# Kernel tuning notes

Measured on AMD Instinct MI355X. Metric: run time of the kernel, lower is better.

The kernel has to match this reference:

```python
import jax, jax.numpy as jnp
from jax import lax

D_MODEL = 1024
BATCH = 16
SEQ = 256
DEPTH = 2
DEC_BATCH = 4
DEC_SEQ = 4096
PAST_LEN = 256

GRID_W = 64
Q_BLOCK = 128
ROPE_THETA = 10000.0
RMS_EPS = 1e-6
NEG_INF = -1e30
MLA_HEADS = 8
MLA_Q_LORA = 256
MLA_KV_LORA = 256
MLA_NOPE_DIM = 64
MLA_ROPE_DIM = 32
MLA_V_DIM = 64
MLA_QK_DIM = MLA_NOPE_DIM + MLA_ROPE_DIM
MLA_SCALE = MLA_QK_DIM ** -0.5
NA_HEADS = 8
NA_HEAD_DIM = 64
NA_WIN_H = 8
NA_WIN_W = 16
NA_SCALE = NA_HEAD_DIM ** -0.5
W_IN_A = MLA_Q_LORA + MLA_KV_LORA + MLA_ROPE_DIM + 3 * NA_HEADS * NA_HEAD_DIM
W_OUT_A = MLA_HEADS * MLA_V_DIM + NA_HEADS * NA_HEAD_DIM
GQA_HEADS = 8
GQA_KV_HEADS = 2
GQA_HEAD_DIM = 128
GQA_SCALE = GQA_HEAD_DIM ** -0.5
W_IN_C = (GQA_HEADS + 2 * GQA_KV_HEADS) * GQA_HEAD_DIM
W_OUT_C = GQA_HEADS * GQA_HEAD_DIM
D_FF = -(-8 * D_MODEL // (3 * 256)) * 256
N_EVEN = (DEPTH + 1) // 2
N_ODD = DEPTH // 2


def rms_norm(x, g):
    xf = x.astype(jnp.float32)
    y = xf * lax.rsqrt(jnp.mean(xf * xf, axis=-1, keepdims=True) + RMS_EPS)
    return (y * g.astype(jnp.float32)).astype(x.dtype)


def ada_modulation(cond, w_mod, b_mod):
    m = jax.nn.silu(cond) @ w_mod + b_mod
    return jnp.split(m, 6, axis=-1)


def modulate(h, shift, scale):
    return h * (1.0 + scale) + shift


def axial_rope_tables(n_tokens, rot_dim):
    t = jnp.arange(n_tokens)
    row = (t // GRID_W).astype(jnp.float32)
    col = (t % GRID_W).astype(jnp.float32)
    axis_dim = rot_dim // 2
    inv_freq = ROPE_THETA ** (-jnp.arange(0, axis_dim, 2, dtype=jnp.float32) / axis_dim)
    ang = jnp.concatenate([row[:, None] * inv_freq, col[:, None] * inv_freq], axis=-1)
    return jnp.cos(ang), jnp.sin(ang)


def apply_rope(x, cos, sin):
    half = x.shape[-1] // 2
    xf = x.astype(jnp.float32)
    x1, x2 = xf[..., :half], xf[..., half:]
    c = cos[None, :, None, :]
    s = sin[None, :, None, :]
    return jnp.concatenate([x1 * c - x2 * s, x1 * s + x2 * c], axis=-1).astype(x.dtype)


def attend_blocked(q, k, v, scale):
    b, t, h, dq = q.shape
    hk, dv = k.shape[2], v.shape[-1]
    g = h // hk
    nb = t // Q_BLOCK
    qb = q.reshape(b, nb, Q_BLOCK, hk, g, dq).transpose(1, 0, 2, 3, 4, 5)

    def block(qi):
        s = jnp.einsum('bqkgd,bskd->bkgqs', qi, k).astype(jnp.float32) * scale
        p = jax.nn.softmax(s, axis=-1).astype(v.dtype)
        return jnp.einsum('bkgqs,bskd->bqkgd', p, v)

    o = lax.map(block, qb)
    return o.transpose(1, 0, 2, 3, 4, 5).reshape(b, t, h, dv)


def neighbourhood_attention(q, k, v, k_ctx, v_ctx, rpb):
    b, t, h, d = q.shape
    n_rows = t // GRID_W
    wh = min(NA_WIN_H, n_rows)
    qg = q.reshape(b, n_rows, GRID_W, h, d).transpose(1, 0, 2, 3, 4)
    kg = k.reshape(b, n_rows, GRID_W, h, d)
    vg = v.reshape(b, n_rows, GRID_W, h, d)
    rows = jnp.arange(n_rows)
    row_start = jnp.clip(rows - wh // 2, 0, n_rows - wh)
    cols = jnp.arange(GRID_W)
    col_start = jnp.clip(cols - NA_WIN_W // 2, 0, GRID_W - NA_WIN_W)
    col_mask = (cols[None, :] >= col_start[:, None]) & (cols[None, :] < col_start[:, None] + NA_WIN_W)
    dc_idx = jnp.clip(cols[None, :] - cols[:, None] + NA_WIN_W - 1, 0, 2 * NA_WIN_W - 2)

    def one_row(args):
        q_r, r, rs = args
        k_band = lax.dynamic_slice_in_dim(kg, rs, wh, axis=1)
        v_band = lax.dynamic_slice_in_dim(vg, rs, wh, axis=1)
        dr_idx = rs + jnp.arange(wh) - r + NA_WIN_H - 1
        bias = rpb[:, dr_idx][:, :, dc_idx]
        s_band = jnp.einsum('bqhd,bikhd->bhqik', q_r, k_band).astype(jnp.float32) * NA_SCALE
        s_band = s_band + bias.transpose(0, 2, 1, 3)[None].astype(jnp.float32)
        s_band = jnp.where(col_mask[:, None, :], s_band, NEG_INF)
        s_band = s_band.reshape(b, h, GRID_W, wh * GRID_W)
        s_ctx = jnp.einsum('bqhd,bchd->bhqc', q_r, k_ctx).astype(jnp.float32) * NA_SCALE
        p = jax.nn.softmax(jnp.concatenate([s_band, s_ctx], axis=-1), axis=-1).astype(v.dtype)
        p_band = p[..., :wh * GRID_W].reshape(b, h, GRID_W, wh, GRID_W)
        p_ctx = p[..., wh * GRID_W:]
        return (jnp.einsum('bhqik,bikhd->bqhd', p_band, v_band)
                + jnp.einsum('bhqc,bchd->bqhd', p_ctx, v_ctx))

    o = lax.map(one_row, (qg, rows, row_start))
    return o.transpose(1, 0, 2, 3, 4).reshape(b, t, h, d)


def even_project(h, w_in, q_norm, w_uq, kv_norm, w_ukv):
    b, L, _ = h.shape
    p = h @ w_in
    i0 = MLA_Q_LORA
    i1 = i0 + MLA_KV_LORA
    i2 = i1 + MLA_ROPE_DIM
    na_w = NA_HEADS * NA_HEAD_DIM
    cq, ckv, krope, nq, nk, nv = jnp.split(p, [i0, i1, i2, i2 + na_w, i2 + 2 * na_w], axis=-1)
    q = (rms_norm(cq, q_norm) @ w_uq).reshape(b, L, MLA_HEADS, MLA_QK_DIM)
    ckv = rms_norm(ckv, kv_norm)
    shp = (b, L, NA_HEADS, NA_HEAD_DIM)
    return q, ckv, krope, nq.reshape(shp), nk.reshape(shp), nv.reshape(shp)


def mla_expand(ckv, w_ukv, k_rope):
    b, L, _ = ckv.shape
    kv = (ckv @ w_ukv).reshape(b, L, MLA_HEADS, MLA_NOPE_DIM + MLA_V_DIM)
    k_nope, v = kv[..., :MLA_NOPE_DIM], kv[..., MLA_NOPE_DIM:]
    k_r = jnp.broadcast_to(k_rope[:, :, None, :], (b, L, MLA_HEADS, MLA_ROPE_DIM))
    return jnp.concatenate([k_nope, k_r], axis=-1), v


def even_mixer_context(h, w_in, q_norm, w_uq, kv_norm, w_ukv, w_out):
    b, L, _ = h.shape
    q, ckv, krope, nq, nk, nv = even_project(h, w_in, q_norm, w_uq, kv_norm, w_ukv)
    k, v = mla_expand(ckv, w_ukv, krope)
    a_mla = attend_blocked(q, k, v, MLA_SCALE)
    a_na = attend_blocked(nq, nk, nv, NA_SCALE)
    out = jnp.concatenate([a_mla.reshape(b, L, -1), a_na.reshape(b, L, -1)], axis=-1) @ w_out
    return out, ckv, krope, nk, nv


def even_mixer_latent(h, c_ckv, c_krope, c_nk, c_nv, w_in, q_norm, w_uq, kv_norm, w_ukv, rpb, w_out,
                      cos, sin):
    b, L, _ = h.shape
    q, ckv, krope, nq, nk, nv = even_project(h, w_in, q_norm, w_uq, kv_norm, w_ukv)
    q = jnp.concatenate([q[..., :MLA_NOPE_DIM], apply_rope(q[..., MLA_NOPE_DIM:], cos, sin)], axis=-1)
    krope = apply_rope(krope[:, :, None, :], cos, sin)[:, :, 0, :]
    k_lat, v_lat = mla_expand(ckv, w_ukv, krope)
    k_ctx, v_ctx = mla_expand(c_ckv, w_ukv, c_krope)
    a_mla = attend_blocked(q, jnp.concatenate([k_lat, k_ctx], axis=1),
                           jnp.concatenate([v_lat, v_ctx], axis=1), MLA_SCALE)
    a_na = neighbourhood_attention(nq, nk, nv, c_nk, c_nv, rpb)
    return jnp.concatenate([a_mla.reshape(b, L, -1), a_na.reshape(b, L, -1)], axis=-1) @ w_out


def odd_project(h, w_in, q_norm, k_norm):
    b, L, _ = h.shape
    p = h @ w_in
    q, k, v = jnp.split(p, [GQA_HEADS * GQA_HEAD_DIM, (GQA_HEADS + GQA_KV_HEADS) * GQA_HEAD_DIM], axis=-1)
    q = rms_norm(q.reshape(b, L, GQA_HEADS, GQA_HEAD_DIM), q_norm)
    k = rms_norm(k.reshape(b, L, GQA_KV_HEADS, GQA_HEAD_DIM), k_norm)
    v = v.reshape(b, L, GQA_KV_HEADS, GQA_HEAD_DIM)
    return q, k, v


def odd_mixer_context(h, w_in, q_norm, k_norm, w_out):
    b, L, _ = h.shape
    q, k, v = odd_project(h, w_in, q_norm, k_norm)
    out = attend_blocked(q, k, v, GQA_SCALE).reshape(b, L, -1) @ w_out
    return out, k, v


def odd_mixer_latent(h, c_k, c_v, w_in, q_norm, k_norm, w_out, cos, sin):
    b, L, _ = h.shape
    q, k, v = odd_project(h, w_in, q_norm, k_norm)
    q = apply_rope(q, cos, sin)
    k = apply_rope(k, cos, sin)
    o = attend_blocked(q, jnp.concatenate([k, c_k], axis=1), jnp.concatenate([v, c_v], axis=1), GQA_SCALE)
    return o.reshape(b, L, -1) @ w_out


def swiglu(h, w_in, w_out):
    gate, up = jnp.split(h @ w_in, 2, axis=-1)
    return (jax.nn.silu(gate) * up) @ w_out


def setup_inputs(seed: int = 0) -> dict:
    key = jax.random.key(seed)
    ks = iter(jax.random.split(key, 40))

    def nrm(shape, scale=1.0):
        return jax.random.normal(next(ks), shape, jnp.float32) * scale

    def gain(shape):
        return 1.0 + nrm(shape, 0.05)

    d = D_MODEL
    return {
        "x_prompt": nrm((BATCH, SEQ, d)),
        "x_sample": nrm((DEC_BATCH, DEC_SEQ, d)),
        "cache_mla_ckv": nrm((DEC_BATCH, N_EVEN, PAST_LEN, MLA_KV_LORA)),
        "cache_mla_krope": nrm((DEC_BATCH, N_EVEN, PAST_LEN, MLA_ROPE_DIM)),
        "cache_na_k": nrm((DEC_BATCH, N_EVEN, PAST_LEN, NA_HEADS, NA_HEAD_DIM)),
        "cache_na_v": nrm((DEC_BATCH, N_EVEN, PAST_LEN, NA_HEADS, NA_HEAD_DIM)),
        "cache_gqa_k": nrm((DEC_BATCH, N_ODD, PAST_LEN, GQA_KV_HEADS, GQA_HEAD_DIM)),
        "cache_gqa_v": nrm((DEC_BATCH, N_ODD, PAST_LEN, GQA_KV_HEADS, GQA_HEAD_DIM)),
        "c": nrm((DEC_BATCH, d)),
        "c_ctx": nrm((d,)),
        "w_mod": nrm((DEPTH, d, 6 * d), 0.5 * d ** -0.5),
        "b_mod": nrm((DEPTH, 6 * d), 0.02),
        "norm_mix": gain((DEPTH, d)),
        "norm_ffn": gain((DEPTH, d)),
        "norm_final": gain((d,)),
        "w_in_a": nrm((N_EVEN, d, W_IN_A), d ** -0.5),
        "mla_q_norm": gain((N_EVEN, MLA_Q_LORA)),
        "mla_w_uq": nrm((N_EVEN, MLA_Q_LORA, MLA_HEADS * MLA_QK_DIM), MLA_Q_LORA ** -0.5),
        "mla_kv_norm": gain((N_EVEN, MLA_KV_LORA)),
        "mla_w_ukv": nrm((N_EVEN, MLA_KV_LORA, MLA_HEADS * (MLA_NOPE_DIM + MLA_V_DIM)), MLA_KV_LORA ** -0.5),
        "na_rpb": nrm((N_EVEN, NA_HEADS, 2 * NA_WIN_H - 1, 2 * NA_WIN_W - 1), 0.5),
        "w_out_a": nrm((N_EVEN, W_OUT_A, d), W_OUT_A ** -0.5),
        "w_in_c": nrm((N_ODD, d, W_IN_C), d ** -0.5),
        "gqa_q_norm": gain((N_ODD, GQA_HEAD_DIM)),
        "gqa_k_norm": gain((N_ODD, GQA_HEAD_DIM)),
        "w_out_c": nrm((N_ODD, W_OUT_C, d), W_OUT_C ** -0.5),
        "w_ffn_in": nrm((DEPTH, d, 2 * D_FF), d ** -0.5),
        "w_ffn_out": nrm((DEPTH, D_FF, d), D_FF ** -0.5),
    }


def reference(x_prompt, x_sample, cache_mla_ckv, cache_mla_krope, cache_na_k, cache_na_v, cache_gqa_k,
              cache_gqa_v, c, c_ctx, w_mod, b_mod, norm_mix, norm_ffn, norm_final, w_in_a, mla_q_norm,
              mla_w_uq, mla_kv_norm, mla_w_ukv, na_rpb, w_out_a, w_in_c, gqa_q_norm, gqa_k_norm, w_out_c,
              w_ffn_in, w_ffn_out):
    xp = x_prompt
    xs = x_sample
    n_lat = x_sample.shape[1]
    cos_m, sin_m = axial_rope_tables(n_lat, MLA_ROPE_DIM)
# ... rest of the reference not shown
```

## Files before the change

kernel.hip:

```cpp
#include <hip/hip_runtime.h>
#include <hip/hip_cooperative_groups.h>
#include <cstdint>
#include <cstdio>
namespace cg = cooperative_groups;

#define LAS __attribute__((address_space(3)))
typedef unsigned short bf16_t;
typedef short bf16x8 __attribute__((ext_vector_type(8)));
typedef short s16x4 __attribute__((ext_vector_type(4)));
typedef float f32x4 __attribute__((ext_vector_type(4)));
typedef float f32x16 __attribute__((ext_vector_type(16)));
typedef unsigned u32x4 __attribute__((ext_vector_type(4)));
typedef unsigned u32x2 __attribute__((ext_vector_type(2)));
typedef float f32x2_t __attribute__((ext_vector_type(2)));
typedef __bf16 bf16x2_t __attribute__((ext_vector_type(2)));

__device__ __forceinline__ unsigned cvtpk(float lo, float hi) { f32x2_t v = {lo, hi}; bf16x2_t b = __builtin_convertvector(v, bf16x2_t); return __builtin_bit_cast(unsigned, b); }
__device__ __forceinline__ float bf_lo(unsigned u) { return __uint_as_float(u << 16); }
__device__ __forceinline__ float bf_hi(unsigned u) { return __uint_as_float(u & 0xffff0000u); }
__device__ __forceinline__ int lane_now() { int r; asm volatile("v_mbcnt_lo_u32_b32 %0, -1, 0\n\tv_mbcnt_hi_u32_b32 %0, -1, %0" : "=v"(r)); return r; }
__device__ __forceinline__ float wave_sum(float v, int lane) {
#pragma unroll
    for (int o = 32; o >= 1; o >>= 1) v += __builtin_bit_cast(float, __builtin_amdgcn_ds_bpermute((lane ^ o) << 2, __builtin_bit_cast(int, v)));
    return v;
// ... 95 lines not shown
    return;
#endif
    if (!S.next(0, cur)) return;
    f32x4 acc[2][2][4][2];
#pragma unroll
    for (int a = 0; a < 2; ++a)
#pragma unroll
        for (int b = 0; b < 2; ++b)
#pragma unroll
            for (int m = 0; m < 4; ++m)
#pragma unroll
                for (int n = 0; n < 2; ++n) acc[a][b][m][n] = (f32x4){0.f, 0.f, 0.f, 0.f};
    bf16x8 At[4][2], B0[2][2], B1[2][2];
    const char* cA = (const char*)g.A + (size_t)cur.pm * tA + (size_t)cur.k0 * 2; const char* cB = (const char*)g.Bt + (size_t)cur.pn * tB + (size_t)cur.k0 * 2;
    PG8_STAGE(PG8_SB(0, 0), cB, voffB); PG8_STAGE(PG8_SB(0, 1), cB + hB, voffB); PG8_STAGE(PG8_SA(0, 0), cA, voffA); PG8_STAGE(PG8_SA(0, 1), cA + hA, voffA);
    if (wr == 1) PG8_BAR;
    PG8_WAIT_V(2); PG8_BAR;
    PG8_STAGE(PG8_SB(1, 0), cB + kstep, voffB); PG8_STAGE(PG8_SA(1, 0), cA + kstep, voffA); PG8_STAGE(PG8_SB(1, 1), cB + hB + kstep, voffB);
    PG8_WAIT_V(6); PG8_BAR;
    for (;;) {
        const bool has_next = S.next(ui + 1, nxt);
        const char* nA = has_next ? (const char*)g.A + (size_t)nxt.pm * tA + (size_t)nxt.k0 * 2 : cA; const char* nB = has_next ? (const char*)g.Bt + (size_t)nxt.pn * tB + (size_t)nxt.k0 * 2 : cB;
        const int nt = cur.nt;
#pragma unroll 1
        for (int t = 0; t < nt; t += 2) {
            const bool last = (t == nt - 2);
            const char* a1 = cA + (size_t)(t + 1) * kstep;
            const char* a2 = last ? nA : cA + (size_t)(t + 2) * kstep; const char* b2 = last ? nB : cB + (size_t)(t + 2) * kstep;
            const char* a3 = a2 + kstep; const char* b3 = b2 + kstep;
            PG8_LDB(B0, 0, 0); PG8_LDB(B1, 0, 1); PG8_SCHED; PG8_LDA(At, 0, 0); PG8_STAGE(PG8_SA(1, 1), a1 + hA, voffA);
            PG8_WAIT_V(8); PG8_WAIT_L(0); PG8_BAR; PG8_MMA(0, 0, At, B0); PG8_MMA(0, 1, At, B1); PG8_BAR; PG8_SCHED;
            PG8_LDA(At, 0, 1); PG8_STAGE(PG8_SB(0, 0), b2, voffB); PG8_STAGE(PG8_SB(0, 1), b2 + hB, voffB); PG8_STAGE(PG8_SA(0, 0), a2, voffA);
            PG8_WAIT_V(8); PG8_WAIT_L(0); PG8_BAR; PG8_MMA(1, 0, At, B0); PG8_MMA(1, 1, At, B1); PG8_BAR; PG8_SCHED;
            PG8_LDB(B0, 1, 0); PG8_LDB(B1, 1, 1); PG8_SCHED; PG8_LDA(At, 1, 0); PG8_STAGE(PG8_SA(0, 1), a2 + hA, voffA);
            PG8_WAIT_V(8); PG8_WAIT_L(0); PG8_BAR; PG8_MMA(0, 0, At, B0); PG8_MMA(0, 1, At, B1); PG8_BAR; PG8_SCHED;
            PG8_LDA(At, 1, 1); PG8_STAGE(PG8_SB(1, 0), b3, voffB); PG8_STAGE(PG8_SB(1, 1), b3 + hB, voffB); PG8_STAGE(PG8_SA(1, 0), a3, voffA);
            PG8_WAIT_V(8); PG8_WAIT_L(0); PG8_BAR; PG8_MMA(1, 0, At, B0); PG8_MMA(1, 1, At, B1); PG8_BAR; PG8_SCHED;
        }
        if constexpr (ALIGN_EPI) { if (wr == 0) PG8_BAR; }
        E(acc, cur, wr, wc, fr, fq);
        if (!has_next) break;
#pragma unroll
        for (int a = 0; a < 2; ++a)
#pragma unroll
            for (int b = 0; b < 2; ++b)
#pragma unroll
                for (int m = 0; m < 4; ++m)
#pragma unroll
                    for (int n = 0; n < 2; ++n) acc[a][b][m][n] = (f32x4){0.f, 0.f, 0.f, 0.f};
        cur = nxt; cA = nA; cB = nB; ++ui;
        if constexpr (ALIGN_EPI) { if (wr == 1) PG8_BAR; }
    }
    PG8_WAIT_V(0);
    if constexpr (!ALIGN_EPI) { if (wr == 0) PG8_BAR; }
    PG8_BAR;
#undef PG8_SA
#undef PG8_SB
#undef PG8_STAGE
#undef PG8_LDA
#undef PG8_LDB
#undef PG8_MMA
#undef PG8_WAIT_V
#undef PG8_WAIT_L
#undef PG8_BAR
#undef PG8_SCHED
}

typedef f32x4 AccT[2][2][4][2];
__device__ __forceinline__ u32x4 pack8(const f32x4 v0, const f32x4 v1) { u32x4 w; w.x = cvtpk(v0[0], v0[1]); w.y = cvtpk(v0[2], v0[3]); w.z = cvtpk(v1[0], v1[1]); w.w = cvtpk(v1[2], v1[3]); return w; }

struct EpiStore {
    bf16_t* O; int ldc;
    __device__ __forceinline__ void operator()(const AccT& acc, const Unit& u, int wr, int wc, int fr, int fq) const {
        const int row0 = u.pm * BM + wr * 64 + fr, col0 = u.pn * BM + wc * 32 + 8 * fq;
#pragma unroll
        for (int ai = 0; ai < 2; ++ai)
#pragma unroll
            for (int m = 0; m < 4; ++m) { bf16_t* rowp = O + (size_t)(row0 + ai * HALF + m * 16) * ldc + col0;
#pragma unroll
                for (int bj = 0; bj < 2; ++bj) *(u32x4*)(rowp + bj * HALF) = pack8(acc[ai][bj][m][0], acc[ai][bj][m][1]); }
    }
};
struct EpiInA {
    bf16_t* P; float* st_nk; float* st_nv; float* st_kr; float* st_ckv; const float* qn; const float* kvn; const float* cosM; const float* sinM; bf16_t* KR; LAS float* xch;
    __device__ __forceinline__ void operator()(const AccT& acc, const Unit& u, int wr, int wc, int fr, int fq) const {
        const int row0 = u.pm * BM + wr * 64 + fr, pn = u.pn, col0 = pn * BM + wc * 32 + 8 * fq;
        const bool ctx = u.pm < 16;
        if (pn <= 1) {
            int lane = fr + 16 * fq; asm volatile("" : "+v"(lane));
            float ss[2][4];
#pragma unroll
            for (int ai = 0; ai < 2; ++ai)
#pragma unroll
                for (int m = 0; m < 4; ++m) {
                    float sq = 0.f;
#pragma unroll
                    for (int bj = 0; bj < 2; ++bj)
#pragma unroll
                        for (int n = 0; n < 2; ++n) { const f32x4 v = acc[ai][bj][m][n]; sq += v[0] * v[0] + v[1] * v[1] + v[2] * v[2] + v[3] * v[3]; }
                    sq += __builtin_bit_cast(float, __builtin_amdgcn_ds_bpermute((lane ^ 16) << 2, __builtin_bit_cast(int, sq)));
                    sq += __builtin_bit_cast(float, __builtin_amdgcn_ds_bpermute((lane ^ 32) << 2, __builtin_bit_cast(int, sq)));
                    ss[ai][m] = sq;
                }
            if (fq == 0) {
#pragma unroll
                for (int ai = 0; ai < 2; ++ai)
#pragma unroll
                    for (int m = 0; m < 4; ++m) xch[(ai * HALF + wr * 64 + m * 16 + fr) * 4 + wc] = ss[ai][m];
            }
            asm volatile("s_waitcnt lgkmcnt(0)" ::: "memory"); __builtin_amdgcn_s_barrier(); asm volatile("" ::: "memory");
            const float* g = (pn == 0 ? qn : kvn) + wc * 32 + 8 * fq;
            f32x4 gv[2][2];
#pragma unroll
            for (int bj = 0; bj < 2; ++bj) { gv[bj][0] = *(const f32x4*)(g + bj * HALF); gv[bj][1] = *(const f32x4*)(g + bj * HALF + 4); }
#pragma unroll
            for (int ai = 0; ai < 2; ++ai)
#pragma unroll
                for (int m = 0; m < 4; ++m) {
                    const f32x4 t4 = *(const LAS f32x4*)(xch + (ai * HALF + wr * 64 + m * 16 + fr) * 4);
                    const float rstd = 1.0f / sqrtf(((t4[0] + t4[1]) + (t4[2] + t4[3])) * (1.0f / 256.0f) + RMS_EPS);
                    const int row = row0 + ai * HALF + m * 16;
#pragma unroll
                    for (int bj = 0; bj < 2; ++bj) {
                        const int col = col0 + bj * HALF;
                        const f32x4 v0 = acc[ai][bj][m][0] * rstd * gv[bj][0], v1 = acc[ai][bj][m][1] * rstd * gv[bj][1];
                        *(u32x4*)(P + (size_t)row * LDP + col) = pack8(v0, v1);
                        if (pn == 1 && ctx) { float* d = st_ckv + (size_t)row * 256 + (col - 256); *(f32x4*)d = v0; *(f32x4*)(d + 4) = v1; }
                    }
                }
            return;
        }
        if (pn == 8) {
            if (wc != 0) return;
            int lane = fr + 16 * fq; asm volatile("" : "+v"(lane));
#pragma unroll
            for (int ai = 0; ai < 2; ++ai)
#pragma unroll
                for (int m = 0; m < 4; ++m) {
                    const int row = row0 + ai * HALF + m * 16;
                    const f32x4 v0 = acc[ai][0][m][0], v1 = acc[ai][0][m][1];
                    if (ctx) { float* d = st_kr + (size_t)row * 32 + 8 * fq; *(f32x4*)d = v0; *(f32x4*)(d + 4) = v1; }
                    f32x4 y[2] = {v0, v1};
                    const int t = (row - MCTX) & 4095;
#pragma unroll
                    for (int n = 0; n < 2; ++n) {
                        const f32x4 own = n == 0 ? v0 : v1; f32x4 oth;
#pragma unroll
                        for (int e = 0; e < 4; ++e) oth[e] = __builtin_bit_cast(float, __builtin_amdgcn_ds_bpermute((lane ^ 32) << 2, __builtin_bit_cast(int, own[e])));
                        if (!ctx) {
                            const f32x4 c = *(const f32x4*)(cosM + (size_t)t * 16 + 8 * (fq & 1) + 4 * n), sn = *(const f32x4*)(sinM + (size_t)t * 16 + 8 * (fq & 1) + 4 * n);
                            y[n] = (fq < 2) ? (own * c - oth * sn) : (oth * sn + own * c);
                        }
                    }
                    u32x2 w0, w1; w0.x = cvtpk(y[0][0], y[0][1]); w0.y = cvtpk(y[0][2], y[0][3]); w1.x = cvtpk(y[1][0], y[1][1]); w1.y = cvtpk(y[1][2], y[1][3]);
                    *(u32x2*)(KR + (size_t)row * 32 + 8 * fq) = w0; *(u32x2*)(KR + (size_t)row * 32 + 8 * fq + 4) = w1;
                }
            return;
        }
#pragma unroll
        for (int ai = 0; ai < 2; ++ai)
#pragma unroll
            for (int m = 0; m < 4; ++m) { const int row = row0 + ai * HALF + m * 16;
#pragma unroll
                for (int bj = 0; bj < 2; ++bj) {
                    const int col = col0 + bj * HALF; const f32x4 v0 = acc[ai][bj][m][0], v1 = acc[ai][bj][m][1];
                    *(u32x4*)(P + (size_t)row * LDP + col) = pack8(v0, v1);
                    if (ctx) {
                        float* d = nullptr;
                        if (pn == 4 || pn == 5) d = st_nk + (size_t)row * 512 + (col - 1024);
                        else if (pn == 6 || pn == 7) d = st_nv + (size_t)row * 512 + (col - 1536);
                        if (d) { *(f32x4*)d = v0; *(f32x4*)(d + 4) = v1; }
                    }
                } }
    }
};
struct EpiInC {
    bf16_t* P; float* st_gv;
    __device__ __forceinline__ void operator()(const AccT& acc, const Unit& u, int wr, int wc, int fr, int fq) const {
        const int row0 = u.pm * BM + wr * 64 + fr, pn = u.pn, col0 = pn * BM + wc * 32 + 8 * fq;
        const bool st = (u.pm < 16) && (pn == 5);
#pragma unroll
        for (int ai = 0; ai < 2; ++ai)
#pragma unroll
            for (int m = 0; m < 4; ++m) { const int row = row0 + ai * HALF + m * 16;
#pragma unroll
                for (int bj = 0; bj < 2; ++bj) {
                    const int col = col0 + bj * HALF; const f32x4 v0 = acc[ai][bj][m][0], v1 = acc[ai][bj][m][1];
                    *(u32x4*)(P + (size_t)row * NINC + col) = pack8(v0, v1);
                    if (st) { float* d = st_gv + (size_t)row * 256 + (col - 1280); *(f32x4*)d = v0; *(f32x4*)(d + 4) = v1; }
                } }
    }
};
struct EpiRes {
    const float* srcLo; const float* srcHi; float* dst; const float* gate; bf16_t* part;
    __device__ __forceinline__ void operator()(const AccT& acc, const Unit& u, int wr, int wc, int fr, int fq) const {
        const int row0 = u.pm * BM + wr * 64 + fr, col0 = u.pn * BM + wc * 32 + 8 * fq;
        const int grp = u.pm < 16 ? 4 : ((u.pm - 16) >> 4);
        const float* gp = gate + grp * 6144 + col0;
        f32x4 gv[2][2];
#pragma unroll
        for (int bj = 0; bj < 2; ++bj) { gv[bj][0] = *(const f32x4*)(gp + bj * HALF); gv[bj][1] = *(const f32x4*)(gp + bj * HALF + 4); }
        const float* src = (u.pm < 16) ? srcLo : (srcHi - (size_t)MCTX * D);
#pragma unroll
        for (int ai = 0; ai < 2; ++ai)
#pragma unroll
            for (int m = 0; m < 4; ++m) { const size_t off = (size_t)(row0 + ai * HALF + m * 16) * D + col0;
#pragma unroll
                for (int bj = 0; bj < 2; ++bj) {
                    if (u.part) {
                        bf16_t* d = part + (size_t)(u.part - 1) * 4096 * 1024 + (off - (size_t)16384 * D) + bj * HALF;
                        *(u32x4*)d = pack8(gv[bj][0] * acc[ai][bj][m][0], gv[bj][1] * acc[ai][bj][m][1]);
                    } else {
                    const f32x4 x0 = *(const f32x4*)(src + off + bj * HALF), x1 = *(const f32x4*)(src + off + bj * HALF + 4);
                    *(f32x4*)(dst + off + bj * HALF) = x0 + gv[bj][0] * acc[ai][bj][m][0];
                    *(f32x4*)(dst + off + bj * HALF + 4) = x1 + gv[bj][1] * acc[ai][bj][m][1];
                    }
                } }
    }
};
struct EpiSwiglu {
    bf16_t* HF;
    __device__ __forceinline__ void operator()(const AccT& acc, const Unit& u, int wr, int wc, int fr, int fq) const {
        const int row0 = u.pm * BM + wr * 64 + fr, col0 = u.pn * HALF + wc * 32 + 8 * fq;
#pragma unroll
        for (int ai = 0; ai < 2; ++ai)
#pragma unroll
            for (int m = 0; m < 4; ++m) {
                f32x4 h[2];
#pragma unroll
                for (int n = 0; n < 2; ++n) { const f32x4 gt = acc[ai][0][m][n], up = acc[ai][1][m][n];
#pragma unroll
                    for (int e = 0; e < 4; ++e) { const float s = __builtin_amdgcn_rcpf(1.0f + __builtin_amdgcn_exp2f(-gt[e] * LOG2E)); h[n][e] = gt[e] * s * up[e]; } }
                *(u32x4*)(HF + (size_t)(row0 + ai * HALF + m * 16) * DFF + col0) = pack8(h[0], h[1]);
            }
    }
};
}

struct AttnArgs {
    const bf16_t* Q; int ldq;
    const bf16_t* Ka; int ldka; const bf16_t* Kb; int ldkb; const bf16_t* V; int ldv;
    bf16_t* O; int ldo;
    int qrow0;
    int seg0row, seg0n, seg1row, seg1n;
    float scale_log2;
    int rope; int tpos0;
    const float* cosT; const float* sinT; const float* qnorm;
    const float* rpb; int r0, rsmin;
};
__device__ __forceinline__ void glds16(const void* gsrc, unsigned lds_dst) { unsigned keep;
    asm volatile("s_mov_b32 %0, m0\n\ts_mov_b32 m0, %2\n\ts_nop 0\n\tglobal_load_lds_dwordx4 %1, off\n\ts_mov_b32 m0, %0" : "=&s"(keep) : "v"(gsrc), "s"(lds_dst) : "memory"); }
__device__ __forceinline__ float max3f(float a, float b, float c) { float r; asm("v_max3_f32 %0, %1, %2, %3" : "=v"(r) : "v"(a), "v"(b), "v"(c)); return r; }
__device__ __forceinline__ float max2f(float a, float b) { float r; asm("v_max_f32_e32 %0, %1, %2" : "=v"(r) : "v"(a), "v"(b)); return r; }
// ... 354 lines not shown
            const float rstd = 1.0f / sqrtf(wave_sum(s, lane) * (1.0f / D) + RMS_EPS);
#pragma unroll
            for (int j = 0; j < 4; ++j) {
                const int c = 4 * lane + 256 * j;
                const f32x4 gg = *(const f32x4*)(g + c), s1 = *(const f32x4*)(sc + c), s0 = *(const f32x4*)(sh + c);
                f32x4 y;
#pragma unroll
                for (int e = 0; e < 4; ++e) y[e] = v[q][j][e] * rstd * gg[e] * (1.0f + s1[e]) + s0[e];
                u32x2 w; w.x = cvtpk(y[0], y[1]); w.y = cvtpk(y[2], y[3]);
                *(u32x2*)(H + (size_t)row * D + c) = w;
            }
        }
    }
}

#define XB_TMO      128
#define XB_XCNT(j)  (256  + 64 * (j))
#define XB_XSUB(j)  (1280 + 64 * (j))
#define XB_XGEN(j)  (2304 + 64 * (j))
#define XB_TOP      3328
#define XB_TOPGEN   3392
#define XCD_BAR_WORDS 3456
#define XB_SPIN_CAP (1u << 18)
__device__ __forceinline__ unsigned xb_ld(unsigned* p)              { return __hip_atomic_load(p, __ATOMIC_RELAXED, __HIP_MEMORY_SCOPE_AGENT); }
__device__ __forceinline__ unsigned xb_add(unsigned* p, unsigned v) { return __hip_atomic_fetch_add(p, v, __ATOMIC_RELAXED, __HIP_MEMORY_SCOPE_AGENT); }
__device__ __forceinline__ unsigned xb_xcc_id() { return (unsigned)__builtin_amdgcn_s_getreg((3 << 11) | 20) & 0xFu; }
#define XB_SPIN(cond, bar) do { unsigned _sp = 0; while (cond) { __builtin_amdgcn_s_sleep(1); \
    if ((++_sp & 255u) == 0u) { if (xb_ld(&(bar)[XB_TMO])) break; if (_sp > XB_SPIN_CAP) { atomicAdd(&(bar)[XB_TMO], 1u); break; } } } } while (0)
struct XcdBarrier { unsigned* bar; unsigned x; volatile LAS unsigned* st; int wid; };
__device__ __forceinline__ XcdBarrier xcd_barrier_post(unsigned* bar, volatile LAS unsigned* st, int wid) {
    XcdBarrier b; b.bar = bar; b.x = xb_xcc_id(); b.st = st; b.wid = wid;
    int t0 = wid * 64 + lane_now(); asm volatile("" : "+v"(t0));
    if (t0 == 0) (void)xb_add(&bar[XB_XCNT(b.x)], 1u);
    return b;
}
__device__ __forceinline__ void xcd_barrier_complete(unsigned* bar, unsigned x, unsigned& nloc, unsigned& nx) {
    const unsigned G = gridDim.x * gridDim.y * gridDim.z;
    unsigned sum, cnt, mine, sp = 0u;
    for (;;) {
        sum = 0u; cnt = 0u; mine = 0u;
#pragma unroll
        for (unsigned j = 0; j < 16; ++j) { const unsigned c = xb_ld(&bar[XB_XCNT(j)]); sum += c; cnt += (c > 0u) ? 1u : 0u; mine = (j == x) ? c : mine; }
        if (sum == G) break;
        __builtin_amdgcn_s_sleep(1);
        if ((++sp & 255u) == 0u) { if (xb_ld(&bar[XB_TMO])) break; if (sp > XB_SPIN_CAP) { atomicAdd(&bar[XB_TMO], 1u); break; } }
    }
    nloc = mine > 0u ? mine : 1u; nx = cnt > 0u ? cnt : 1u;
}
__device__ __forceinline__ void xcd_barrier(const XcdBarrier& b) {
    asm volatile("s_waitcnt vmcnt(0)" ::: "memory");
    __syncthreads();
    int t0 = b.wid * 64 + lane_now(); asm volatile("" : "+v"(t0));
    if (t0 == 0) {
        unsigned* bar = b.bar; unsigned bx = b.x; asm volatile("" : "+s"(bar), "+s"(bx));
        __builtin_amdgcn_s_waitcnt(0);
        unsigned nloc = b.st[0], nx = b.st[1];
        if (nloc == 0u) { xcd_barrier_complete(bar, bx, nloc, nx); b.st[0] = nloc; b.st[1] = nx; }
        const unsigned old = xb_add(&bar[XB_XSUB(bx)], 1u);
        const unsigned gen = old / nloc;
        if (old + 1u == (gen + 1u) * nloc) {
            __builtin_amdgcn_fence(__ATOMIC_RELEASE, "agent");
            asm volatile("s_waitcnt vmcnt(0)" ::: "memory");
            const unsigned og = xb_add(&bar[XB_TOP], 1u);
            const unsigned tg = og / nx;
            if (og + 1u == (tg + 1u) * nx) xb_add(&bar[XB_TOPGEN], 1u);
            else XB_SPIN(xb_ld(&bar[XB_TOPGEN]) == tg, bar);
            __builtin_amdgcn_fence(__ATOMIC_ACQUIRE, "agent");
            xb_add(&bar[XB_XGEN(bx)], 1u);
            asm volatile("s_waitcnt vmcnt(0)" ::: "memory");
        } else {
            XB_SPIN(xb_ld(&bar[XB_XGEN(bx)]) == gen, bar);
            __builtin_amdgcn_fence(__ATOMIC_ACQUIRE, "agent");
            asm volatile("s_waitcnt vmcnt(0)" ::: "memory");
        }
    }
    __syncthreads();
}

constexpr int LDS_PTRS = 131072 + 1024;
__device__ __forceinline__ const float* ldsptr(LAS unsigned char* lds, int i) {
    int off = LDS_PTRS + 8 * i; asm volatile("" : "+v"(off));
    const LAS unsigned* p = (const LAS unsigned*)(lds + off);
    const unsigned lo = __builtin_amdgcn_readfirstlane(p[0]), hi = __builtin_amdgcn_readfirstlane(p[1]);
    return (const float*)(((unsigned long long)hi << 32) | lo);
}
#define AIN(k) ldsptr(lds, (k))
#define PH_RELOAD do { asm volatile("" : "+s"(gw), "+s"(bid), "+s"(G), "+s"(NGW)); ws = (unsigned char*)ldsptr(lds, 29); out = (float*)ldsptr(lds, 28); modv = (float*)(ws + WS_MOD); \
    cosM = (float*)(ws + WS_COSM); sinM = (float*)(ws + WS_SINM); cosG = (float*)(ws + WS_COSG); sinG = (float*)(ws + WS_SING); \
    HO = (bf16_t*)(ws + WS_HO); P = (bf16_t*)(ws + WS_P); QM = (bf16_t*)(ws + WS_QM); KV = (bf16_t*)(ws + WS_KV); KR = (bf16_t*)(ws + WS_KR); \
    HF = (bf16_t*)(ws + WS_HF); P2 = (bf16_t*)(ws + WS_P2); KG = (bf16_t*)(ws + WS_KG); VG = (bf16_t*)(ws + WS_VG); x_prompt = AIN(0); x_sample = AIN(1); } while (0)

__global__ void __launch_bounds__(512) fwd_kernel(KArgs args) {
    extern __shared__ __attribute__((aligned(16))) unsigned char lds_raw[];
    LAS unsigned char* lds = (LAS unsigned char*)lds_raw;
    cg::grid_group grid = cg::this_grid();
    const int wid = __builtin_amdgcn_readfirstlane((int)threadIdx.x >> 6);
#define lane0 lane_now()
#define tid0 (wid * 64 + lane_now())
    int G = gridDim.x, bid = blockIdx.x;
    int gw = bid * 8 + wid, NGW = G * 8;
    unsigned char* ws = args.ws;
    float* out = args.out;
    const float* modl = nullptr;
    float* modv = (float*)(ws + WS_MOD);
    float* cosM = (float*)(ws + WS_COSM); float* sinM = (float*)(ws + WS_SINM);
    float* cosG = (float*)(ws + WS_COSG); float* sinG = (float*)(ws + WS_SING);
    bf16_t* HO = (bf16_t*)(ws + WS_HO);
    bf16_t* P = (bf16_t*)(ws + WS_P);
    bf16_t* QM = (bf16_t*)(ws + WS_QM);
    bf16_t* KV = (bf16_t*)(ws + WS_KV);
    bf16_t* KR = (bf16_t*)(ws + WS_KR);
    bf16_t* HF = (bf16_t*)(ws + WS_HF);
    bf16_t* P2 = (bf16_t*)(ws + WS_P2);
    bf16_t* KG = (bf16_t*)(ws + WS_KG);
    bf16_t* VG = (bf16_t*)(ws + WS_VG);
    const float* x_prompt = args.in[0]; const float* x_sample = args.in[1];
    int t00 = tid0; asm volatile("" : "+v"(t00));
    if (t00 == 0) {
        LAS unsigned long long* pp = (LAS unsigned long long*)(lds + LDS_PTRS);
#pragma unroll
        for (int k = 0; k < 28; ++k) pp[k] = (unsigned long long)args.in[k];
        pp[28] = (unsigned long long)args.out; pp[29] = (unsigned long long)args.ws;
    }

    if (args.ws == nullptr) grid.sync();
    if (tid0 < 2) *(volatile LAS unsigned*)(lds + 131072 + 512 + 4 * tid0) = 0u;
    __syncthreads();
    const XcdBarrier xbar = xcd_barrier_post((unsigned*)(ws + WS_BAR), (volatile LAS unsigned*)(lds + 131072 + 512), wid);
    {
        int tid = tid0; asm volatile("" : "+v"(tid)); const int lane = tid & 63;
        int tb = 0;
        tjob(args.in[15], 1024, 2080, (bf16_t*)(ws + WS_WINA), 1, tb, lds, gw, NGW, wid, lane);
        tjob(args.in[17], 256, 768, (bf16_t*)(ws + WS_WUQ), 0, tb, lds, gw, NGW, wid, lane);
        tjob(args.in[19], 256, 1024, (bf16_t*)(ws + WS_WUKV), 0, tb, lds, gw, NGW, wid, lane);
        tjob(args.in[21], 1024, 1024, (bf16_t*)(ws + WS_WOUTA), 0, tb, lds, gw, NGW, wid, lane);
        tjob(args.in[26], 1024, 2 * DFF, (bf16_t*)(ws + WS_WF1_0), 2, tb, lds, gw, NGW, wid, lane);
        tjob(args.in[27], DFF, 1024, (bf16_t*)(ws + WS_WF2_0), 0, tb, lds, gw, NGW, wid, lane);
        { u32x4* z = (u32x4*)((bf16_t*)(ws + WS_WINA) + (size_t)2080 * 1024); const int n16 = 224 * 1024 * 2 / 16;
          for (int i = bid * 512 + tid; i < n16; i += G * 512) z[i] = (u32x4){0u, 0u, 0u, 0u}; }
        for (int i = bid * 512 + tid; i < 4096 * 80; i += G * 512) {
            int t, j, pos; float ex;
            if (i < 4096 * 16) { t = i >> 4; j = i & 15; pos = (j < 8) ? (t >> 6) : (t & 63); ex = (float)(2 * (j & 7)) * (1.0f / 16.0f); }
            else { const int i2 = i - 4096 * 16; t = i2 >> 6; j = i2 & 63; pos = (j < 32) ? (t >> 6) : (t & 63); ex = (float)(2 * (j & 31)) * (1.0f / 64.0f); }
            const float x = exp2f(-ex * 13.287712379549449f), x2 = x * x;
            float cb = 1.0f + x2 * (-0.5f + x2 * (4.1666666666666664e-2f + x2 * (-1.3888888888888889e-3f + x2 * (2.4801587301587302e-5f + x2 * (-2.7557319223985888e-7f)))));
            float sb = x * (1.0f + x2 * (-1.6666666666666666e-1f + x2 * (8.3333333333333332e-3f + x2 * (-1.9841269841269841e-4f + x2 * (2.7557319223985893e-6f + x2 * (-2.5052108385441720e-8f))))));
            float rc = 1.0f, rs = 0.0f;
#pragma unroll
            for (int bb = 0; bb < 6; ++bb) {
                if (pos & (1 << bb)) { const float tt = rc * cb - rs * sb; rs = rc * sb + rs * cb; rc = tt; }
                const float t2 = cb * cb - sb * sb; sb = 2.0f * cb * sb; cb = t2;
            }
            if (i < 4096 * 16) { cosM[i] = rc; sinM[i] = rs; } else { cosG[i - 4096 * 16] = rc; sinG[i - 4096 * 16] = rs; }
        }
        for (int j = gw; j < 1024; j += NGW) {
            const size_t row = MTOK + j;
            { const f32x4 v = *(const f32x4*)(args.in[2] + (size_t)j * 256 + 4 * lane); u32x2 w; w.x = cvtpk(v[0], v[1]); w.y = cvtpk(v[2], v[3]); *(u32x2*)(P + row * LDP + 256 + 4 * lane) = w; }
#pragma unroll
            for (int q = 0; q < 2; ++q) {
                const f32x4 v = *(const f32x4*)(args.in[4] + (size_t)j * 512 + 256 * q + 4 * lane); u32x2 w; w.x = cvtpk(v[0], v[1]); w.y = cvtpk(v[2], v[3]); *(u32x2*)(P + row * LDP + 1024 + 256 * q + 4 * lane) = w;
                const f32x4 u = *(const f32x4*)(args.in[5] + (size_t)j * 512 + 256 * q + 4 * lane); u32x2 w2; w2.x = cvtpk(u[0], u[1]); w2.y = cvtpk(u[2], u[3]); *(u32x2*)(P + row * LDP + 1536 + 256 * q + 4 * lane) = w2;
            }
            if (lane < 16) { const float v0 = args.in[3][(size_t)j * 32 + 2 * lane], v1 = args.in[3][(size_t)j * 32 + 2 * lane + 1]; *(unsigned*)(KR + row * 32 + 2 * lane) = cvtpk(v0, v1); }
        }
        __syncthreads();
        if (bid < 192) {
            const int l = bid / 96, col0 = (bid % 96) * 64;
            LAS float* scond = (LAS float*)lds;
            LAS float* red = (LAS float*)(lds + 20480);
            for (int i = tid; i < 5 * 1024; i += 512) { const int gI = i >> 10, k = i & 1023; const float x = (gI < 4) ? args.in[8][gI * 1024 + k] : args.in[9][k]; scond[i] = x / (1.0f + expf(-x)); }
            __syncthreads();
            const int cq = tid & 15, kl = tid >> 4;
            f32x4 acc[5];
#pragma unroll
            for (int gI = 0; gI < 5; ++gI) acc[gI] = (f32x4){0.f, 0.f, 0.f, 0.f};
            const float* wp = args.in[10] + (size_t)l * 1024 * 6144 + col0 + 4 * cq;
#pragma unroll 2
            for (int k = kl; k < 1024; k += 32) {
                const f32x4 w = *(const f32x4*)(wp + (size_t)k * 6144);
#pragma unroll
                for (int gI = 0; gI < 5; ++gI) acc[gI] += w * scond[gI * 1024 + k];
            }
#pragma unroll
            for (int gI = 0; gI < 5; ++gI) *(LAS f32x4*)(red + (kl * 5 + gI) * 64 + 4 * cq) = acc[gI];
            __syncthreads();
            if (tid < 320) { const int gI = tid >> 6, c = tid & 63; float s = args.in[11][l * 6144 + col0 + c];
                for (int k2 = 0; k2 < 32; ++k2) s += red[(k2 * 5 + gI) * 64 + c];
                modv[(l * 5 + gI) * 6144 + col0 + c] = s; }
            __syncthreads();
        }
    }
    xcd_barrier(xbar); PH_RELOAD;

#pragma unroll
    for (int l = 0; l < 2; ++l) {
        PH_RELOAD; modl = modv + l * 5 * 6144;
        if (l == 0) norm_mod_rows(x_prompt, x_sample, AIN(12), modl, 0, 1, HO, gw, NGW, lane0);
        else norm_mod_rows(out, out + (size_t)MCTX * D, AIN(12) + 1024, modl, 0, 1, HO, gw, NGW, lane0, (G == 256) ? (const bf16_t*)(ws + WS_PART) : nullptr, out);
        xcd_barrier(xbar); PH_RELOAD; modl = modv + l * 5 * 6144;

        if (l == 0) {
            {
                pg8::Gemm g{HO, (const bf16_t*)(ws + WS_WINA), MTOK, NINA, 1024, 1024, 1024};
                pg8::StaticOrder S; S.init(MTOK, NINA, G, bid, 1024);
                pg8::EpiInA E{P, out + O_NAK, out + O_NAV, out + O_KROPE, out + O_CKV, AIN(16), AIN(18), cosM, sinM, KR, (LAS float*)(lds + 131072 + 4096)};
                if (DBG_GM & 1) pg8::gemm_phase<pg8::EpiInA, true>(lds, g, S, E, wid);
            }
            xcd_barrier(xbar); PH_RELOAD; modl = modv + l * 5 * 6144;
            {
                pg8::Gemm g{P, (const bf16_t*)(ws + WS_WUQ), MTOK, 768, 256, LDP, 256};
                pg8::StaticOrder S; S.init(g.M, g.N, G, bid, 256);
                pg8::EpiStore E{QM, 768};
                if (DBG_GM & 2) pg8::gemm_phase<pg8::EpiStore, true>(lds, g, S, E, wid);
            }
            {
                pg8::Gemm g{P + 256, (const bf16_t*)(ws + WS_WUKV), MALL, 1024, 256, LDP, 256};
                pg8::StaticOrder S; S.init(g.M, g.N, G, bid, 256);
                pg8::EpiStore E{KV, 1024};
                if (DBG_GM & 2) pg8::gemm_phase<pg8::EpiStore, true>(lds, g, S, E, wid);
            }
            xcd_barrier(xbar); PH_RELOAD; modl = modv + l * 5 * 6144;
            {
                bf16_t* O = HO;
                const float mla_sc = 0.10206207261596575f * LOG2E, na_sc = 0.125f * LOG2E;
                int bidl = bid; asm volatile("" : "+s"(bidl));
                const bool xmap = (G == 256); const int xcd = bidl & 7, jb = bidl >> 3;
                for (int u = bidl; u < 1280; u += G) {
                    AttnArgs a{};
                    a.O = nullptr;
                    if (u < 512) {
                        const int v = jb + 32 * (u >> 8), b = xmap ? (xcd >> 1) : (u >> 7), h = xmap ? ((xcd & 1) * 4 + (v >> 4)) : ((u >> 4) & 7), qb = xmap ? (v & 15) : (u & 15);
                        a.Q = QM + h * 96; a.ldq = 768; a.Ka = KV + h * 128; a.ldka = 1024; a.Kb = KR; a.ldkb = 32; a.V = KV + h * 128 + 64; a.ldv = 1024;
                        a.O = O + h * 64; a.ldo = 1024; a.qrow0 = MCTX + b * 4096 + qb * 256; a.seg0row = MCTX + b * 4096; a.seg0n = 4096; a.seg1row = MTOK + b * 256; a.seg1n = 256;
                        a.scale_log2 = mla_sc; a.rope = 1; a.tpos0 = qb * 256; a.cosT = cosM; a.sinT = sinM;
                        attn_unit<96, 64, 8, 1, false>(lds, a, wid);
                    } else if (u < 1024) {
                        const int w = u - 512, v = jb + 32 * (w >> 8), b = xmap ? (xcd >> 1) : (w >> 7), h = xmap ? ((xcd & 1) * 4 + (v >> 4)) : ((w >> 4) & 7), qb = xmap ? (v & 15) : (w & 15), r0 = 4 * qb;
                        const int rsmin = min(max(r0 - 4, 0), 56), rsmax = min(max(r0 + 3 - 4, 0), 56), nb = rsmax + 8 - rsmin;
                        a.Q = P + 512 + h * 64; a.ldq = LDP; a.Ka = P + 1024 + h * 64; a.ldka = LDP; a.Kb = a.Ka; a.ldkb = LDP; a.V = P + 1536 + h * 64; a.ldv = LDP;
                        a.O = O + 512 + h * 64; a.ldo = 1024; a.qrow0 = MCTX + b * 4096 + qb * 256; a.seg0row = MTOK + b * 256; a.seg0n = 256; a.seg1row = MCTX + b * 4096 + rsmin * 64; a.seg1n = nb * 64;
                        a.scale_log2 = na_sc; a.rpb = AIN(20) + h * 465; a.r0 = r0; a.rsmin = rsmin;
                        attn_unit<64, 64, 8, 0, true>(lds, a, wid);
                    } else if (u < 1152) {
                        const int v = u - 1024, b = v >> 3, h = v & 7;
                        a.Q = QM + h * 96; a.ldq = 768; a.Ka = KV + h * 128; a.ldka = 1024; a.Kb = KR; a.ldkb = 32; a.V = KV + h * 128 + 64; a.ldv = 1024;
                        a.O = O + h * 64; a.ldo = 1024; a.qrow0 = b * 256; a.seg0row = b * 256; a.seg0n = 256; a.seg1row = 0; a.seg1n = 0;
                        a.scale_log2 = mla_sc; a.rope = 0; a.tpos0 = 0; a.cosT = cosM; a.sinT = sinM;
                        attn_unit<96, 64, 8, 1, false>(lds, a, wid);
                    } else {
                        const int v = u - 1152, b = v >> 3, h = v & 7;
                        a.Q = P + 512 + h * 64; a.ldq = LDP; a.Ka = P + 1024 + h * 64; a.ldka = LDP; a.Kb = a.Ka; a.ldkb = LDP; a.V = P + 1536 + h * 64; a.ldv = LDP;
                        a.O = O + 512 + h * 64; a.ldo = 1024; a.qrow0 = b * 256; a.seg0row = b * 256; a.seg0n = 256; a.seg1row = 0; a.seg1n = 0;
                        a.scale_log2 = na_sc;
                        attn_unit<64, 64, 8, 0, false>(lds, a, wid);
                    }
                }
            }
            xcd_barrier(xbar); PH_RELOAD; modl = modv + l * 5 * 6144;
        } else {
            {
                pg8::Gemm g{HO, (const bf16_t*)(ws + WS_WINC), MTOK, NINC, 1024, 1024, 1024};
                pg8::StaticOrder S; S.init(MTOK, NINC, G, bid, 1024);
                pg8::EpiInC E{P2, out + O_GV};
                if (DBG_GM & 4) pg8::gemm_phase<pg8::EpiInC, true>(lds, g, S, E, wid);
            }
            xcd_barrier(xbar); PH_RELOAD; modl = modv + l * 5 * 6144;
            int lane = lane0; asm volatile("" : "+v"(lane));
            for (int row = gw; row < MALL; row += NGW) {
                if (row < MTOK) {
                    const bf16_t* pr = P2 + (size_t)row * NINC;
#pragma unroll
                    for (int kvh = 0; kvh < 2; ++kvh) {
                        const float x1 = __uint_as_float((unsigned)pr[1024 + kvh * 128 + lane] << 16), x2 = __uint_as_float((unsigned)pr[1024 + kvh * 128 + 64 + lane] << 16);
                        const float ss = wave_sum(x1 * x1 + x2 * x2, lane);
                        const float rstd = 1.0f / sqrtf(ss * (1.0f / 128.0f) + RMS_EPS);
                        float k1 = x1 * rstd * AIN(24)[lane], k2 = x2 * rstd * AIN(24)[64 + lane];
                        if (row < MCTX) { out[O_GK + (size_t)row * 256 + kvh * 128 + lane] = k1; out[O_GK + (size_t)row * 256 + kvh * 128 + 64 + lane] = k2; }
                        else { const int t = (row - MCTX) & 4095; const float c = cosG[t * 64 + lane], s = sinG[t * 64 + lane];
                            const float n1 = k1 * c - k2 * s, n2 = k1 * s + k2 * c; k1 = n1; k2 = n2; }
                        KG[(size_t)row * 256 + kvh * 128 + lane] = (bf16_t)(cvtpk(k1, 0.f) & 0xffffu); KG[(size_t)row * 256 + kvh * 128 + 64 + lane] = (bf16_t)(cvtpk(k2, 0.f) & 0xffffu);
                    }
                    *(u32x2*)(VG + (size_t)row * 256 + 4 * lane) = *(const u32x2*)(pr + 1280 + 4 * lane);
                } else {
                    const int j = row - MTOK;
                    const f32x4 kk = *(const f32x4*)(AIN(6) + (size_t)j * 256 + 4 * lane), vv = *(const f32x4*)(AIN(7) + (size_t)j * 256 + 4 * lane);
                    u32x2 w; w.x = cvtpk(kk[0], kk[1]); w.y = cvtpk(kk[2], kk[3]); *(u32x2*)(KG + (size_t)row * 256 + 4 * lane) = w;
                    w.x = cvtpk(vv[0], vv[1]); w.y = cvtpk(vv[2], vv[3]); *(u32x2*)(VG + (size_t)row * 256 + 4 * lane) = w;
                }
            }
// ... 98 lines not shown
```

Before: 1.901 ms.

## Move q/kv RMS-norm and k-rope rotary out of GEMM epilogue into row pass

Removes the q-latent/kv-latent RMS-norm (with its LDS exchange and block barrier) and the rotary-key handling from the input-projection GEMM epilogue. Unfused, the GEMM just stores raw bf16 outputs, and a separate grid-wide per-row pass renormalises P in place, writes the ckv state and applies rotary to the krope slice. The aim is a lighter epilogue with no intra-tile barrier. The cost is an extra grid barrier, a reread and rewrite of P, and an extra bf16 rounding before the norm. Also casts LDS-loaded pointers to global address space.

```diff
diff --git a/kernel.hip b/kernel.hip
--- a/kernel.hip
+++ b/kernel.hip
@@ -201,93 +201,24 @@
     }
 };
 struct EpiInA {
-    bf16_t* P; float* st_nk; float* st_nv; float* st_kr; float* st_ckv; const float* qn; const float* kvn; const float* cosM; const float* sinM; bf16_t* KR; LAS float* xch;
+    bf16_t* P; float* st_nk; float* st_nv; float* st_kr;
     __device__ __forceinline__ void operator()(const AccT& acc, const Unit& u, int wr, int wc, int fr, int fq) const {
         const int row0 = u.pm * BM + wr * 64 + fr, pn = u.pn, col0 = pn * BM + wc * 32 + 8 * fq;
         const bool ctx = u.pm < 16;
-        if (pn <= 1) {
-            int lane = fr + 16 * fq; asm volatile("" : "+v"(lane));
-            float ss[2][4];
-#pragma unroll
-            for (int ai = 0; ai < 2; ++ai)
-#pragma unroll
-                for (int m = 0; m < 4; ++m) {
-                    float sq = 0.f;
-#pragma unroll
-                    for (int bj = 0; bj < 2; ++bj)
-#pragma unroll
-                        for (int n = 0; n < 2; ++n) { const f32x4 v = acc[ai][bj][m][n]; sq += v[0] * v[0] + v[1] * v[1] + v[2] * v[2] + v[3] * v[3]; }
-                    sq += __builtin_bit_cast(float, __builtin_amdgcn_ds_bpermute((lane ^ 16) << 2, __builtin_bit_cast(int, sq)));
-                    sq += __builtin_bit_cast(float, __builtin_amdgcn_ds_bpermute((lane ^ 32) << 2, __builtin_bit_cast(int, sq)));
-                    ss[ai][m] = sq;
-                }
-            if (fq == 0) {
-#pragma unroll
-                for (int ai = 0; ai < 2; ++ai)
-#pragma unroll
-                    for (int m = 0; m < 4; ++m) xch[(ai * HALF + wr * 64 + m * 16 + fr) * 4 + wc] = ss[ai][m];
-            }
-            asm volatile("s_waitcnt lgkmcnt(0)" ::: "memory"); __builtin_amdgcn_s_barrier(); asm volatile("" ::: "memory");
-            const float* g = (pn == 0 ? qn : kvn) + wc * 32 + 8 * fq;
-            f32x4 gv[2][2];
-#pragma unroll
-            for (int bj = 0; bj < 2; ++bj) { gv[bj][0] = *(const f32x4*)(g + bj * HALF); gv[bj][1] = *(const f32x4*)(g + bj * HALF + 4); }
-#pragma unroll
-            for (int ai = 0; ai < 2; ++ai)
-#pragma unroll
-                for (int m = 0; m < 4; ++m) {
-                    const f32x4 t4 = *(const LAS f32x4*)(xch + (ai * HALF + wr * 64 + m * 16 + fr) * 4);
-                    const float rstd = 1.0f / sqrtf(((t4[0] + t4[1]) + (t4[2] + t4[3])) * (1.0f / 256.0f) + RMS_EPS);
-                    const int row = row0 + ai * HALF + m * 16;
-#pragma unroll
-                    for (int bj = 0; bj < 2; ++bj) {
-                        const int col = col0 + bj * HALF;
-                        const f32x4 v0 = acc[ai][bj][m][0] * rstd * gv[bj][0], v1 = acc[ai][bj][m][1] * rstd * gv[bj][1];
-                        *(u32x4*)(P + (size_t)row * LDP + col) = pack8(v0, v1);
-                        if (pn == 1 && ctx) { float* d = st_ckv + (size_t)row * 256 + (col - 256); *(f32x4*)d = v0; *(f32x4*)(d + 4) = v1; }
-                    }
-                }
-            return;
-        }
-        if (pn == 8) {
-            if (wc != 0) return;
-            int lane = fr + 16 * fq; asm volatile("" : "+v"(lane));
-#pragma unroll
-            for (int ai = 0; ai < 2; ++ai)
-#pragma unroll
-                for (int m = 0; m < 4; ++m) {
-                    const int row = row0 + ai * HALF + m * 16;
-                    const f32x4 v0 = acc[ai][0][m][0], v1 = acc[ai][0][m][1];
-                    if (ctx) { float* d = st_kr + (size_t)row * 32 + 8 * fq; *(f32x4*)d = v0; *(f32x4*)(d + 4) = v1; }
-                    f32x4 y[2] = {v0, v1};
-                    const int t = (row - MCTX) & 4095;
-#pragma unroll
-                    for (int n = 0; n < 2; ++n) {
-                        const f32x4 own = n == 0 ? v0 : v1; f32x4 oth;
-#pragma unroll
-                        for (int e = 0; e < 4; ++e) oth[e] = __builtin_bit_cast(float, __builtin_amdgcn_ds_bpermute((lane ^ 32) << 2, __builtin_bit_cast(int, own[e])));
-                        if (!ctx) {
-                            const f32x4 c = *(const f32x4*)(cosM + (size_t)t * 16 + 8 * (fq & 1) + 4 * n), sn = *(const f32x4*)(sinM + (size_t)t * 16 + 8 * (fq & 1) + 4 * n);
-                            y[n] = (fq < 2) ? (own * c - oth * sn) : (oth * sn + own * c);
-                        }
-                    }
-                    u32x2 w0, w1; w0.x = cvtpk(y[0][0], y[0][1]); w0.y = cvtpk(y[0][2], y[0][3]); w1.x = cvtpk(y[1][0], y[1][1]); w1.y = cvtpk(y[1][2], y[1][3]);
-                    *(u32x2*)(KR + (size_t)row * 32 + 8 * fq) = w0; *(u32x2*)(KR + (size_t)row * 32 + 8 * fq + 4) = w1;
-                }
-            return;
-        }
 #pragma unroll
         for (int ai = 0; ai < 2; ++ai)
 #pragma unroll
             for (int m = 0; m < 4; ++m) { const int row = row0 + ai * HALF + m * 16;
 #pragma unroll
                 for (int bj = 0; bj < 2; ++bj) {
+                    if (pn == 8 && (bj != 0 || wc != 0)) continue;
                     const int col = col0 + bj * HALF; const f32x4 v0 = acc[ai][bj][m][0], v1 = acc[ai][bj][m][1];
                     *(u32x4*)(P + (size_t)row * LDP + col) = pack8(v0, v1);
                     if (ctx) {
                         float* d = nullptr;
                         if (pn == 4 || pn == 5) d = st_nk + (size_t)row * 512 + (col - 1024);
                         else if (pn == 6 || pn == 7) d = st_nv + (size_t)row * 512 + (col - 1536);
+                        else if (pn == 8) d = st_kr + (size_t)row * 32 + (col - 2048);
                         if (d) { *(f32x4*)d = v0; *(f32x4*)(d + 4) = v1; }
                     }
                 } }
@@ -808,7 +739,7 @@
     int off = LDS_PTRS + 8 * i; asm volatile("" : "+v"(off));
     const LAS unsigned* p = (const LAS unsigned*)(lds + off);
     const unsigned lo = __builtin_amdgcn_readfirstlane(p[0]), hi = __builtin_amdgcn_readfirstlane(p[1]);
-    return (const float*)(((unsigned long long)hi << 32) | lo);
+    return (const float*)(const __attribute__((address_space(1))) float*)(((unsigned long long)hi << 32) | lo);
 }
 #define AIN(k) ldsptr(lds, (k))
 #define PH_RELOAD do { asm volatile("" : "+s"(gw), "+s"(bid), "+s"(G), "+s"(NGW)); ws = (unsigned char*)ldsptr(lds, 29); out = (float*)ldsptr(lds, 28); modv = (float*)(ws + WS_MOD); \
@@ -929,8 +860,31 @@
             {
                 pg8::Gemm g{HO, (const bf16_t*)(ws + WS_WINA), MTOK, NINA, 1024, 1024, 1024};
                 pg8::StaticOrder S; S.init(MTOK, NINA, G, bid, 1024);
-                pg8::EpiInA E{P, out + O_NAK, out + O_NAV, out + O_KROPE, out + O_CKV, AIN(16), AIN(18), cosM, sinM, KR, (LAS float*)(lds + 131072 + 4096)};
+                pg8::EpiInA E{P, out + O_NAK, out + O_NAV, out + O_KROPE};
                 if (DBG_GM & 1) pg8::gemm_phase<pg8::EpiInA, true>(lds, g, S, E, wid);
+            }
+            xcd_barrier(xbar); PH_RELOAD; modl = modv + l * 5 * 6144;
+            int lane = lane0; asm volatile("" : "+v"(lane));
+            for (int row = gw; row < MTOK; row += NGW) {
+                bf16_t* pr = P + (size_t)row * LDP;
+                const u32x2 a = *(const u32x2*)(pr + 4 * lane), b = *(const u32x2*)(pr + 256 + 4 * lane);
+                float x[4] = {bf_lo(a.x), bf_hi(a.x), bf_lo(a.y), bf_hi(a.y)}, y[4] = {bf_lo(b.x), bf_hi(b.x), bf_lo(b.y), bf_hi(b.y)};
+                const float sx = wave_sum(x[0] * x[0] + x[1] * x[1] + x[2] * x[2] + x[3] * x[3], lane);
+                const float sy = wave_sum(y[0] * y[0] + y[1] * y[1] + y[2] * y[2] + y[3] * y[3], lane);
+                const float rx = 1.0f / sqrtf(sx * (1.0f / 256.0f) + RMS_EPS), ry = 1.0f / sqrtf(sy * (1.0f / 256.0f) + RMS_EPS);
+                const f32x4 gq = *(const f32x4*)(AIN(16) + 4 * lane), gk = *(const f32x4*)(AIN(18) + 4 * lane);
+                f32x4 xn, yn;
+#pragma unroll
+                for (int e = 0; e < 4; ++e) { xn[e] = x[e] * rx * gq[e]; yn[e] = y[e] * ry * gk[e]; }
+                u32x2 w; w.x = cvtpk(xn[0], xn[1]); w.y = cvtpk(xn[2], xn[3]); *(u32x2*)(pr + 4 * lane) = w;
+                w.x = cvtpk(yn[0], yn[1]); w.y = cvtpk(yn[2], yn[3]); *(u32x2*)(pr + 256 + 4 * lane) = w;
+                if (row < MCTX) *(f32x4*)(out + O_CKV + (size_t)row * 256 + 4 * lane) = yn;
+                if (lane < 16) {
+                    float x1 = __uint_as_float((unsigned)pr[2048 + lane] << 16), x2 = __uint_as_float((unsigned)pr[2064 + lane] << 16);
+                    if (row >= MCTX) { const int t = (row - MCTX) & 4095; const float c = cosM[t * 16 + lane], s = sinM[t * 16 + lane];
+                        const float n1 = x1 * c - x2 * s, n2 = x1 * s + x2 * c; x1 = n1; x2 = n2; }
+                    KR[(size_t)row * 32 + lane] = (bf16_t)(cvtpk(x1, 0.f) & 0xffffu); KR[(size_t)row * 32 + 16 + lane] = (bf16_t)(cvtpk(x2, 0.f) & 0xffffu);
+                }
             }
             xcd_barrier(xbar); PH_RELOAD; modl = modv + l * 5 * 6144;
             {
```

After: 1.856 ms (median of 2 runs). 1.02x faster.
